# Kernel optimization log

Measured on AMD Instinct MI355X. Metric: run time of the kernel, lower is better.

Reference implementation:

```python
import math
import jax, jax.numpy as jnp
from jax import lax

D_MODEL = 1024
BATCH = 32
SEQ = 256
DEPTH = 4
DEC_BATCH = 4
DEC_SEQ = 4096

GRID_W = 64
N_MIXERS = 3
N_SSD = (DEPTH + 2) // 3
N_HY = (DEPTH + 1) // 3
N_LRU = DEPTH // 3
ALPHA = (2.0 * DEPTH) ** 0.25
BETA = (8.0 * DEPTH) ** -0.25
LN_EPS = 1e-5
RMS_EPS = 1e-5

SSD_INNER = 2 * D_MODEL
SSD_HEADDIM = 64
SSD_HEADS = SSD_INNER // SSD_HEADDIM
SSD_GROUPS = 8
SSD_STATE = 128
SSD_CONV = 4
SSD_CHUNK = 128
SSD_XBC = SSD_INNER + 2 * SSD_GROUPS * SSD_STATE
SSD_PROJ = SSD_INNER + SSD_XBC + 2 * SSD_HEADS

HY_WIDTH = D_MODEL
HY_ORDER = 2
HY_SHORT = 3
HY_BANDS = 16
HY_EMB = 2 * HY_BANDS + 1
HY_FFN = 64
HY_FAST_DECAY = 0.3
HY_SLOW_DECAY = 1.5
HY_TARGET = 1e-2

LRU_WIDTH = D_MODEL
LRU_BLOCKS = 4
LRU_BLOCK = LRU_WIDTH // LRU_BLOCKS
LRU_CONV = 4
LRU_C = 8.0


f32 = jnp.float32


def layer_norm(x, g, b):
    xf = x.astype(f32)
    mu = jnp.mean(xf, -1, keepdims=True)
    var = jnp.mean(jnp.square(xf - mu), -1, keepdims=True)
    return ((xf - mu) * lax.rsqrt(var + LN_EPS) * g + b).astype(x.dtype)


def rms_norm(x, g):
    xf = x.astype(f32)
    return (xf * lax.rsqrt(jnp.mean(xf * xf, -1, keepdims=True) + RMS_EPS) * g).astype(x.dtype)


def dw_conv(x, w, b):
    K = w.shape[0]
    left = (K - 1) // 2
    right = K - 1 - left
    L = x.shape[1]
    xp = jnp.pad(x, ((0, 0), (left, right), (0, 0)))
    out = xp[:, 0:L] * w[0]
    for k in range(1, K):
        out = out + xp[:, k:k + L] * w[k]
    return out + b


def modulation(cond, w, b):
    m = jax.nn.silu(cond) @ w + b
    shift, scale, gate = jnp.split(m, 3, axis=-1)
    return shift[:, None], scale[:, None], gate[:, None]


def to_col_major(x):
    b, L, C = x.shape
    rows = L // GRID_W
    return x.reshape(b, rows, GRID_W, C).transpose(0, 2, 1, 3).reshape(b, L, C)


def from_col_major(x):
    b, L, C = x.shape
    rows = L // GRID_W
    return x.reshape(b, GRID_W, rows, C).transpose(0, 2, 1, 3).reshape(b, L, C)


def flip(t):
    return jnp.flip(t, axis=1)


def ssd_scan(x, dt, A, B, C, h0):
    b, L, H, P = x.shape
    G, N = B.shape[2], B.shape[3]
    Hg = H // G
    Q = SSD_CHUNK
    nc = L // Q
    xc = x.reshape(b, nc, Q, G, Hg, P)
    dtc = dt.reshape(b, nc, Q, G, Hg)
    Bc = B.reshape(b, nc, Q, G, N)
    Cc = C.reshape(b, nc, Q, G, N)
    acum = jnp.cumsum(dtc * A.reshape(G, Hg), axis=2)
    xdt = xc * dtc[..., None]
    seg = acum[:, :, :, None] - acum[:, :, None]
    mask = jnp.tril(jnp.ones((Q, Q), dtype=bool))[:, :, None, None]
    decay = jnp.exp(jnp.where(mask, seg, -jnp.inf))
    scores = jnp.einsum('bcign,bcjgn->bcijg', Cc, Bc)
    y_diag = jnp.einsum('bcijg,bcijgh,bcjghp->bcighp', scores, decay, xdt)
    decay_end = jnp.exp(acum[:, :, -1:] - acum)
    states = jnp.einsum('bcqgn,bcqgh,bcqghp->bcghpn', Bc, decay_end, xdt).astype(f32)
    chunk_decay = jnp.exp(acum[:, :, -1])

    def step(h, inp):
        s, d = inp
        return h * d[..., None, None] + s, h

    h0g = h0.astype(f32).reshape(b, G, Hg, P, N)
    h_last, h_prev = lax.scan(step, h0g, (jnp.swapaxes(states, 0, 1), jnp.swapaxes(chunk_decay, 0, 1)))
    h_prev = jnp.swapaxes(h_prev, 0, 1)
    y_off = jnp.einsum('bcqgn,bcghpn,bcqgh->bcqghp', Cc, h_prev, jnp.exp(acum))
    y = (y_diag + y_off).reshape(b, L, H, P)
    return y, h_last.reshape(b, H, P, N)


def ssd_mixer(h, in_w, conv_w, conv_b, dt_bias, a_log, d_skip, norm_g, out_w, h0_f, h0_b):
    b, L, _ = h.shape
    proj = h @ in_w
    z, xbc, dt_raw = jnp.split(proj, [SSD_INNER, SSD_INNER + SSD_XBC], axis=-1)
    xbc = jax.nn.silu(dw_conv(xbc, conv_w, conv_b))
    xs, Bm, Cm = jnp.split(xbc, [SSD_INNER, SSD_INNER + SSD_GROUPS * SSD_STATE], axis=-1)
    xs = xs.reshape(b, L, SSD_HEADS, SSD_HEADDIM)
    Bm = Bm.reshape(b, L, SSD_GROUPS, SSD_STATE)
    Cm = Cm.reshape(b, L, SSD_GROUPS, SSD_STATE)
    dt = jax.nn.softplus(dt_raw.astype(f32).reshape(b, L, 2, SSD_HEADS) + dt_bias.astype(f32))
    A = -jnp.exp(a_log.astype(f32))
    y_f, hf = ssd_scan(xs, dt[:, :, 0], A[0], Bm, Cm, h0_f)
    y_b, hb = ssd_scan(flip(xs), flip(dt[:, :, 1]), A[1], flip(Bm), flip(Cm), h0_b)
    y = y_f + flip(y_b) + xs * d_skip[:, None]
    y = y.reshape(b, L, SSD_INNER) * jax.nn.silu(z)
    y = rms_norm(y, norm_g)
    return (y @ out_w).astype(h.dtype), hf, hb


def hyena_filters(L, f_w1, f_b1, f_w2, f_b2, f_w3, f_freq):
    t = jnp.arange(L, dtype=f32) / L
    w = 2.0 * math.pi * jnp.arange(L, dtype=f32) / L
    fr = jnp.linspace(1e-4, HY_BANDS - 1, HY_BANDS, dtype=f32)
    ang = w[:, None] * fr
    z = jnp.concatenate([t[:, None], jnp.cos(ang), jnp.sin(ang)], axis=-1)
    hdn = jnp.sin(f_freq[0] * (z @ f_w1 + f_b1))
    hdn = jnp.sin(f_freq[1] * (hdn @ f_w2 + f_b2))
    k = (hdn @ f_w3).reshape(L, HY_ORDER, 2, HY_WIDTH)
    max_decay = math.log(HY_TARGET) / HY_FAST_DECAY
    min_decay = math.log(HY_TARGET) / HY_SLOW_DECAY
    deltas = jnp.linspace(min_decay, max_decay, HY_WIDTH, dtype=f32)
    window = jnp.exp(-t[:, None] * jnp.abs(deltas))
    k = k * window[:, None, None, :]
    return k / jnp.sum(jnp.abs(k), axis=(0, 2), keepdims=True)


def long_conv_bidir(u, k_fwd, k_bwd, bias):
    L = u.shape[1]
    n = 2 * L
    k_full = jnp.concatenate([k_fwd, jnp.zeros_like(k_fwd[:1]), jnp.flip(k_bwd[1:], axis=0)], axis=0)
    uf = jnp.fft.rfft(u.astype(f32), n=n, axis=1)
    kf = jnp.fft.rfft(k_full.astype(f32), n=n, axis=0)
    y = jnp.fft.irfft(uf * kf[None], n=n, axis=1)[:, :L]
    return (y + u * bias).astype(u.dtype)


def hyena_mixer(h, in_w, conv_w, conv_b, f_w1, f_b1, f_w2, f_b2, f_w3, f_freq, f_bias, out_w):
    L = h.shape[1]
    proj = h @ in_w
    vx, z = jnp.split(proj, [3 * HY_WIDTH], axis=-1)
    vx = dw_conv(vx, conv_w, conv_b)
    v, x1, x2 = jnp.split(vx, 3, axis=-1)
    k = hyena_filters(L, f_w1, f_b1, f_w2, f_b2, f_w3, f_freq)
    u = v
    for o, g in enumerate((x1, x2)):
        u = g * long_conv_bidir(u, k[:, o, 0], k[:, o, 1], f_bias[o])
    y = u * jax.nn.silu(z)
    return (y @ out_w).astype(h.dtype)


def linear_scan(a, bx, h0):
    def combine(l, r):
        a_l, b_l = l
        a_r, b_r = r
        return a_l * a_r, a_r * b_l + b_r
    a_cum, b_cum = lax.associative_scan(combine, (a, bx), axis=1)
    hs = a_cum * h0.astype(f32)[:, None] + b_cum
    return hs, hs[:, -1]


def rglru_mixer(h, in_w, conv_w, conv_b, gate_w, gate_b, a_param, out_w, h0_f, h0_b):
    b, L, _ = h.shape
    xr, z = jnp.split(h @ in_w, 2, axis=-1)
    xr = dw_conv(xr, conv_w, conv_b)
    xblk = xr.reshape(b, L, LRU_BLOCKS, LRU_BLOCK)
    gates = jnp.einsum('blnk,dgnkj->dgblnj', xblk, gate_w).reshape(2, 2, b, L, LRU_WIDTH)
    gates = jax.nn.sigmoid((gates + gate_b[:, :, None, None, :]).astype(f32))
    r, i = gates[:, 0], gates[:, 1]
    log_a = -LRU_C * r * jax.nn.softplus(-a_param.astype(f32))[:, None, None]
    a = jnp.exp(log_a)
    mult = jnp.sqrt(jnp.maximum(-jnp.expm1(2.0 * log_a), 0.0))
    bx = mult * i * xr.astype(f32)[None]
    y_f, hf = linear_scan(a[0], bx[0], h0_f)
    y_b, hb = linear_scan(flip(a[1]), flip(bx[1]), h0_b)
    y = (y_f + flip(y_b)) * jax.nn.silu(z)
    return (y @ out_w).astype(h.dtype), hf, hb


def setup_inputs(seed: int = 0) -> dict:
    key = jax.random.key(seed)
    ks = iter(jax.random.split(key, 48))

    def nrm(shape, scale):
        return jax.random.normal(next(ks), shape, f32) * scale

    def gain(shape):
        return 1.0 + nrm(shape, 0.02)

    D = D_MODEL
    dt0 = jnp.exp(jax.random.uniform(next(ks), (N_SSD, 2, SSD_HEADS), f32, math.log(1e-3), math.log(1e-1)))
    a0 = jax.random.uniform(next(ks), (N_LRU, 2, LRU_WIDTH), f32, 0.9, 0.999)
    return {
        'x_prompt': nrm((BATCH, SEQ, D), 1.0),
        'x_sample': nrm((DEC_BATCH, DEC_SEQ, D), 1.0),
        'state_ssd': nrm((DEC_BATCH, N_SSD, 2, SSD_HEADS, SSD_HEADDIM, SSD_STATE), 0.5),
        'state_lru': nrm((DEC_BATCH, N_LRU, 2, LRU_WIDTH), 0.5),
        'c': nrm((DEC_BATCH, D), 1.0),
        'c_ctx': nrm((D,), 1.0),
        'mod_w': nrm((DEPTH, D, 3 * D), 0.3 * D ** -0.5),
        'mod_b': nrm((DEPTH, 3 * D), 0.02),
        'ln_g': gain((DEPTH, D)),
        'ln_b': nrm((DEPTH, D), 0.02),
        'ssd_in_w': nrm((N_SSD, D, SSD_PROJ), D ** -0.5),
        'ssd_conv_w': nrm((N_SSD, SSD_CONV, SSD_XBC), SSD_CONV ** -0.5),
        'ssd_conv_b': nrm((N_SSD, SSD_XBC), 0.02),
        'ssd_dt_bias': dt0 + jnp.log(-jnp.expm1(-dt0)),
        'ssd_a_log': jnp.log(jax.random.uniform(next(ks), (N_SSD, 2, SSD_HEADS), f32, 1.0, 16.0)),
        'ssd_d': gain((N_SSD, SSD_HEADS)),
        'ssd_norm_g': gain((N_SSD, SSD_INNER)),
        'ssd_out_w': nrm((N_SSD, SSD_INNER, D), BETA * SSD_INNER ** -0.5),
        'hy_in_w': nrm((N_HY, D, 4 * HY_WIDTH), D ** -0.5),
        'hy_conv_w': nrm((N_HY, HY_SHORT, 3 * HY_WIDTH), HY_SHORT ** -0.5),
        'hy_conv_b': nrm((N_HY, 3 * HY_WIDTH), 0.02),
        'hy_f_w1': nrm((N_HY, HY_EMB, HY_FFN), HY_EMB ** -0.5),
        'hy_f_b1': nrm((N_HY, HY_FFN), 0.02),
        'hy_f_w2': nrm((N_HY, HY_FFN, HY_FFN), HY_FFN ** -0.5),
        'hy_f_b2': nrm((N_HY, HY_FFN), 0.02),
        'hy_f_w3': nrm((N_HY, HY_FFN, HY_ORDER * 2 * HY_WIDTH), HY_FFN ** -0.5),
        'hy_f_freq': gain((N_HY, 2, HY_FFN)),
        'hy_f_bias': nrm((N_HY, HY_ORDER, HY_WIDTH), 0.5),
        'hy_out_w': nrm((N_HY, HY_WIDTH, D), BETA * HY_WIDTH ** -0.5),
        'lru_in_w': nrm((N_LRU, D, 2 * LRU_WIDTH), D ** -0.5),
        'lru_conv_w': nrm((N_LRU, LRU_CONV, LRU_WIDTH), LRU_CONV ** -0.5),
        'lru_conv_b': nrm((N_LRU, LRU_WIDTH), 0.02),
        'lru_gate_w': nrm((N_LRU, 2, 2, LRU_BLOCKS, LRU_BLOCK, LRU_BLOCK), LRU_BLOCK ** -0.5),
        'lru_gate_b': nrm((N_LRU, 2, 2, LRU_WIDTH), 0.02),
        'lru_a_param': jnp.log(a0) - jnp.log1p(-a0),
        'lru_out_w': nrm((N_LRU, LRU_WIDTH, D), BETA * LRU_WIDTH ** -0.5),
    }


def reference(x_prompt, x_sample, state_ssd, state_lru, c, c_ctx, mod_w, mod_b, ln_g, ln_b,
# ... rest of the reference not shown
```

## Files before the change

### kernel.hip

```cpp
#include <hip/hip_runtime.h>
#include <hip/hip_bf16.h>
#include <hip/hip_cooperative_groups.h>
#include <stdint.h>
#include <cstdio>
namespace cg = cooperative_groups;

typedef unsigned short bf16_t;
typedef __attribute__((ext_vector_type(8))) short bf16x8;
typedef __attribute__((ext_vector_type(16))) float f32x16;
typedef __attribute__((ext_vector_type(4))) unsigned int u32x4;
typedef __attribute__((ext_vector_type(2))) unsigned int u32x2;
typedef __attribute__((ext_vector_type(4))) float f32x4;
typedef float f32x4_t __attribute__((ext_vector_type(4)));
typedef float f32x2_t __attribute__((ext_vector_type(2)));

#define T_CTX 8192
#define T_ALL 24576
#define DM 1024
#define NTHR 256
#define SMEM_BYTES 69632
#define WG_THREADS 512
#define WG_SMEM 162304
#define ALPHA_RES 1.6817928305074290f
#define LN_EPS 1e-5f
// ... 666 lines not shown
  }
  PG8_WAIT_V(0);
  if (wr == 0) PG8_BAR;
  PG8_BAR;
#undef PG8_SA
#undef PG8_SB
#undef PG8_STAGE
#undef PG8_LDA
#undef PG8_LDB
#undef PG8_MMA
#undef PG8_WAIT_V
#undef PG8_WAIT_L
#undef PG8_BAR
#undef PG8_SCHED
#undef PG8_APTR
#undef PG8_BPTR
}

struct EpiBf16 {
  static constexpr bool PERM = true;
  bf16_t* O; size_t ldc;
  __device__ __forceinline__ void operator()(const f32x4 (&acc)[2][2][4][2], const Unit& u, int wr, int wc, int fr, int fq) const {
    const int row0 = u.pm * BM + wr * 64 + fr, col0 = u.pn * BM + wc * 32 + 8 * fq;
#pragma unroll
    for (int ai = 0; ai < 2; ++ai)
#pragma unroll
      for (int m = 0; m < 4; ++m) {
        bf16_t* rowp = O + (size_t)(row0 + ai * HALF + m * 16) * ldc + col0;
#pragma unroll
        for (int bj = 0; bj < 2; ++bj) {
          const f32x4 v0 = acc[ai][bj][m][0], v1 = acc[ai][bj][m][1];
          u32x4 w; w.x = pack2(v0[0], v0[1]); w.y = pack2(v0[2], v0[3]); w.z = pack2(v1[0], v1[1]); w.w = pack2(v1[2], v1[3]);
          *(u32x4*)(rowp + bj * HALF) = w;
        }
      }
  }
};
struct EpiSsdIn {
  static constexpr bool PERM = true;
  bf16_t* z; bf16_t* xbc; float* dt; const float* dt_bias;
  __device__ __forceinline__ void operator()(const f32x4 (&acc)[2][2][4][2], const Unit& u, int wr, int wc, int fr, int fq) const {
    const int row0 = u.pm * BM + wr * 64 + fr, colt = u.pn * BM + wc * 32 + 8 * fq;
    if (u.pn < 24) {
      bf16_t* base = u.pn < 8 ? z : xbc; const size_t ldc = u.pn < 8 ? 2048 : 4096; const int col0 = u.pn < 8 ? colt : colt - 2048;
#pragma unroll
      for (int ai = 0; ai < 2; ++ai)
#pragma unroll
        for (int m = 0; m < 4; ++m) {
          bf16_t* rowp = base + (size_t)(row0 + ai * HALF + m * 16) * ldc + col0;
#pragma unroll
          for (int bj = 0; bj < 2; ++bj) {
            const f32x4 v0 = acc[ai][bj][m][0], v1 = acc[ai][bj][m][1];
            u32x4 w; w.x = pack2(v0[0], v0[1]); w.y = pack2(v0[2], v0[3]); w.z = pack2(v1[0], v1[1]); w.w = pack2(v1[2], v1[3]);
            *(u32x4*)(rowp + bj * HALF) = w;
          }
        }
    } else {
      const int c0 = wc * 32 + 8 * fq;
      if (c0 < 64) {
#pragma unroll
        for (int ai = 0; ai < 2; ++ai)
#pragma unroll
          for (int m = 0; m < 4; ++m) {
            float* rowp = dt + (size_t)(row0 + ai * HALF + m * 16) * 64 + c0;
#pragma unroll
            for (int n = 0; n < 2; ++n) {
              const f32x4 v = acc[ai][0][m][n];
              f32x4 o;
#pragma unroll
              for (int e = 0; e < 4; ++e) o[e] = softplusf(v[e] + dt_bias[c0 + 4 * n + e]);
              *(f32x4*)(rowp + 4 * n) = o;
            }
          }
      }
    }
  }
};
struct EpiOut {
  static constexpr bool PERM = true;
  bf16_t* res; const float* modv_layer; const float* rstd; bf16_t* part2;
  __device__ __forceinline__ void operator()(const f32x4 (&acc)[2][2][4][2], const Unit& u, int wr, int wc, int fr, int fq) const {
    const int row0 = u.pm * BM + wr * 64 + fr, col0 = u.pn * BM + wc * 32 + 8 * fq;
    const bool second = u.part == 2;
#pragma unroll
    for (int ai = 0; ai < 2; ++ai)
#pragma unroll
      for (int m = 0; m < 4; ++m) {
        const int row = row0 + ai * HALF + m * 16;
        const int mrow = row < T_CTX ? 0 : 1 + ((row - T_CTX) >> 12);
        const float rs = rstd ? rstd[row] : 1.f;
        const float* gp = modv_layer + (size_t)mrow * 3072 + 2048 + col0;
        bf16_t* rowp = second ? part2 + (size_t)(row - 16384) * DM + col0 : res + (size_t)row * DM + col0;
#pragma unroll
        for (int bj = 0; bj < 2; ++bj) {
          const f32x4 g0 = *(const f32x4*)(gp + bj * HALF), g1 = *(const f32x4*)(gp + bj * HALF + 4);
          u32x4 xw = {0u, 0u, 0u, 0u};
          if (!second) xw = *(const u32x4*)(rowp + bj * HALF);
          const float al = second ? 0.f : ALPHA_RES;
          const f32x4 v0 = acc[ai][bj][m][0], v1 = acc[ai][bj][m][1];
          u32x4 o;
          o.x = pack2(al * bflo(xw.x) + g0.x * (v0[0] * rs), al * bfhi(xw.x) + g0.y * (v0[1] * rs));
          o.y = pack2(al * bflo(xw.y) + g0.z * (v0[2] * rs), al * bfhi(xw.y) + g0.w * (v0[3] * rs));
          o.z = pack2(al * bflo(xw.z) + g1.x * (v1[0] * rs), al * bfhi(xw.z) + g1.y * (v1[1] * rs));
          o.w = pack2(al * bflo(xw.w) + g1.z * (v1[2] * rs), al * bfhi(xw.w) + g1.w * (v1[3] * rs));
          *(u32x4*)(rowp + bj * HALF) = o;
        }
      }
  }
};
struct EpiLruGate {
  static constexpr bool PERM = true;
  bf16_t* gates; const float* gate_b; const bf16_t* xc; const float* a_param;
  __device__ __forceinline__ void operator()(const f32x4 (&acc)[2][2][4][2], const Unit& u, int wr, int wc, int fr, int fq) const {
    const int nb = u.pn >> 2, dir = (u.pn >> 1) & 1, half = u.pn & 1;
    const int row0 = u.pm * BM + wr * 64 + fr, ch0 = nb * 256 + half * 128 + wc * 32 + 8 * fq;
    float br[8], bi[8], sp[8];
#pragma unroll
    for (int e = 0; e < 8; ++e) {
      br[e] = gate_b[(2 * dir) * 1024 + ch0 + e]; bi[e] = gate_b[(2 * dir + 1) * 1024 + ch0 + e];
      sp[e] = -8.f * softplusf(-a_param[dir * 1024 + ch0 + e]);
    }
#pragma unroll
    for (int ai = 0; ai < 2; ++ai)
#pragma unroll
      for (int m = 0; m < 4; ++m) {
        const size_t ro = (size_t)(row0 + ai * HALF + m * 16) * 1024 + ch0;
        const u32x4 xv = *(const u32x4*)(xc + ro);
        const float x[8] = {bflo(xv.x), bfhi(xv.x), bflo(xv.y), bfhi(xv.y), bflo(xv.z), bfhi(xv.z), bflo(xv.w), bfhi(xv.w)};
        float la[8], bx[8];
#pragma unroll
        for (int e = 0; e < 8; ++e) {
          const float e1 = 1.f + __expf(-fminf(fmaxf(acc[ai][0][m][e >> 2][e & 3] + br[e], -30.f), 30.f));
          const float e2 = 1.f + __expf(-fminf(fmaxf(acc[ai][1][m][e >> 2][e & 3] + bi[e], -30.f), 30.f));
          const float q = __builtin_amdgcn_rcpf(e1 * e2);
          la[e] = (q * e2) * sp[e];
          bx[e] = (q * e1) * x[e];
        }
        u32x4 w0, w1;
        w0.x = pack2(la[0], la[1]); w0.y = pack2(la[2], la[3]); w0.z = pack2(la[4], la[5]); w0.w = pack2(la[6], la[7]);
        w1.x = pack2(bx[0], bx[1]); w1.y = pack2(bx[2], bx[3]); w1.z = pack2(bx[4], bx[5]); w1.w = pack2(bx[6], bx[7]);
        *(u32x4*)(gates + (size_t)(2 * dir) * T_ALL * 1024 + ro) = w0;
        *(u32x4*)(gates + (size_t)(2 * dir + 1) * T_ALL * 1024 + ro) = w1;
      }
  }
};
}

template <int KW, bool SILU>
__device__ __forceinline__ void phase_dwconv(const bf16_t* __restrict__ src, int ld_src, bf16_t* __restrict__ dst, int ld_dst, int CH,
                             const float* __restrict__ w, const float* __restrict__ b, bool colmajor, int bid, int nblk, int cxw) {
  const int tidx = opaque_tid(cxw);
  const int cpr = CH / 8;
  const size_t total = (size_t)T_ALL * cpr;
  float wreg[KW][8], breg[8]; int wc0 = -1;
  for (size_t idx = (size_t)bid * NTHR + tidx; idx < total; idx += (size_t)nblk * NTHR) {
    int tok = (int)(idx / cpr), c0 = (int)(idx % cpr) * 8;
    if (c0 != wc0) {
      wc0 = c0;
#pragma unroll
      for (int e = 0; e < 8; ++e) breg[e] = b[c0 + e];
#pragma unroll
      for (int k = 0; k < KW; ++k)
#pragma unroll
        for (int e = 0; e < 8; ++e) wreg[k][e] = w[(size_t)k * CH + c0 + e];
    }
    TokInfo ti = tokinfo(tok);
    bool cm = colmajor && ti.s >= 32;
    int pos = seqpos2off(ti.l, cm);
    float acc[8];
#pragma unroll
    for (int e = 0; e < 8; ++e) acc[e] = breg[e];
#pragma unroll
    for (int k = 0; k < KW; ++k) {
      int pp = pos + k - 1;
      if (pp < 0 || pp >= ti.L) continue;
      int tk = ti.base + seqpos2off(pp, cm);
      u32x4 xv = *(const u32x4*)(src + (size_t)tk * ld_src + c0);
      const float* wk = wreg[k];
      acc[0] += wk[0] * bflo(xv.x); acc[1] += wk[1] * bfhi(xv.x);
      acc[2] += wk[2] * bflo(xv.y); acc[3] += wk[3] * bfhi(xv.y);
      acc[4] += wk[4] * bflo(xv.z); acc[5] += wk[5] * bfhi(xv.z);
      acc[6] += wk[6] * bflo(xv.w); acc[7] += wk[7] * bfhi(xv.w);
    }
    if (SILU) {
#pragma unroll
      for (int e = 0; e < 8; ++e) acc[e] = siluf(acc[e]);
    }
    u32x4 o;
    o.x = pack2(acc[0], acc[1]); o.y = pack2(acc[2], acc[3]); o.z = pack2(acc[4], acc[5]); o.w = pack2(acc[6], acc[7]);
    *(u32x4*)(dst + (size_t)tok * ld_dst + c0) = o;
  }
}

__device__ __forceinline__ void phase_ssd_conv(const Params& p, int slot, bool colmajor, int bid, int nblk, unsigned char* smem, unsigned* wg_bar, int cxw) {
  const int tid = opaque_tid(cxw);
  VB_DECL(wg_bar);
  const bf16_t* raw = (const bf16_t*)(p.scratch + SC_SSD_XBC);
  bf16_t* out = (bf16_t*)(p.scratch + SC_SSD_XBCC);
  bf16_t* XT = (bf16_t*)(p.scratch + SC_SSD_XT);
  bf16_t* BT = (bf16_t*)(p.scratch + SC_SSD_BT);
  bf16_t* BF = (bf16_t*)(p.scratch + SC_SSD_BF);
  bf16_t* CF = (bf16_t*)(p.scratch + SC_SSD_CF);
  const float* cw = p.ssd_conv_w + (size_t)slot * 4 * 4096;
  const float* cb = p.ssd_conv_b + slot * 4096;
  bf16_t* tl = (bf16_t*)smem;
  bf16_t* rt = tl + 64 * 72;
  const int rr = tid >> 2, cpart = tid & 3;
  const int NITEMS = 384 * 64;
  u32x4 pre[2][3];
#define CONV_PREFETCH(SET, ITEM) do { const int it_ = (ITEM); const int ptile_ = it_ >> 6, ct_ = it_ & 63; \
    const TokInfo ti_ = tokinfo(ptile_ * 64); const bool cm_ = colmajor && ti_.s >= 32; \
    _Pragma("unroll") for (int i_ = 0; i_ < 3; ++i_) { const int q_ = tid + i_ * 256; const int row_ = q_ >> 3, c8_ = (q_ & 7) * 8; \
      const int pp_ = ti_.l - 1 + row_; u32x4 v_ = {0u, 0u, 0u, 0u}; \
      if (row_ < 67 && pp_ >= 0 && pp_ < ti_.L) v_ = *(const u32x4*)(raw + (size_t)(ti_.base + seqpos2off(pp_, cm_)) * 4096 + ct_ * 64 + c8_); \
      pre[SET][i_] = v_; } } while (0)
  if (bid < NITEMS) CONV_PREFETCH(0, bid);
  if (bid + nblk < NITEMS) CONV_PREFETCH(1, bid + nblk);
  {
    const int lane_ = tid & 63, w_ = cxw & 3, r_ = lane_ & 31, hh_ = lane_ >> 5, ti_ = w_ >> 1, tj_ = w_ & 1;
// ... 168 lines not shown
      const float* h0 = p.state_ssd + ((((size_t)(s - 32) * 2 + slot) * 2 + dir) * 32 + h) * 8192 + (size_t)pcol * 128;
#pragma unroll
      for (int t2 = 0; t2 < 2; ++t2)
#pragma unroll
        for (int qd = 0; qd < 4; ++qd) {
          f32x4 v = *(const f32x4*)(h0 + 32 * (2 * it + t2) + 8 * qd + 4 * hh);
          hacc[t2][4 * qd] = v.x; hacc[t2][4 * qd + 1] = v.y; hacc[t2][4 * qd + 2] = v.z; hacc[t2][4 * qd + 3] = v.w;
        }
    } else {
#pragma unroll
      for (int t2 = 0; t2 < 2; ++t2)
#pragma unroll
        for (int e = 0; e < 16; ++e) hacc[t2][e] = 0.f;
    }
#define SCAN_PTOK(c) (base + 64 * (dir ? nchunks - 1 - (c) : (c)))
#define SCAN_DMA_DTX(pt0) do { \
      _Pragma("unroll") for (int i_ = 0; i_ < 2; ++i_) { \
        const bf16_t* src_ = XT + (size_t)(h * 64 + 16 * w + 8 * i_ + (lane >> 3)) * T_ALL + (pt0) + (lane & 7) * 8; \
        __builtin_amdgcn_global_load_lds((const unsigned*)src_, (PG8_LAS unsigned*)((unsigned char*)sXd + (16 * w + 8 * i_) * 128), 16, 0, 0); } \
      { const int tok_ = base + seqpos2off((pt0) - base + lane, cm); \
        const float* dsrc_ = dtb + (size_t)tok_ * 64 + dir * 32 + h; \
        __builtin_amdgcn_global_load_lds((const unsigned*)dsrc_, (PG8_LAS unsigned*)sDt, 4, 0, 0); } } while (0)
#define SCAN_DMA(pt0) do { \
      _Pragma("unroll") for (int i_ = 0; i_ < 6; ++i_) { const int q_ = cxw + 8 * (i_ & 1); \
        const bf16_t* src_; \
        if (i_ < 4) src_ = (i_ < 2 ? CF : BF) + ((((size_t)((pt0) >> 5) + (q_ >> 3)) * 8 + g) * 8 + (q_ & 7)) * 512 + lane * 8; \
        else src_ = BT + ((((size_t)((pt0) >> 4) + (q_ >> 2)) * 8 + g) * 4 + (q_ & 3)) * 512 + lane * 8; \
        __builtin_amdgcn_global_load_lds((const unsigned*)src_, (PG8_LAS unsigned*)(wg_smem + SCAN_PRIV + (i_ >> 1) * 16384 + q_ * 1024), 16, 0, 0); } } while (0)
#define SCAN_WRITE_STATE() do { \
      _Pragma("unroll") for (int t2 = 0; t2 < 2; ++t2) _Pragma("unroll") for (int qd = 0; qd < 4; ++qd) { \
        u32x2 o_; o_.x = pack2(hacc[t2][4 * qd], hacc[t2][4 * qd + 1]); o_.y = pack2(hacc[t2][4 * qd + 2], hacc[t2][4 * qd + 3]); \
        *(u32x2*)(sH + pcol * SH_STRIDE + 32 * (2 * it + t2) + 8 * qd + 4 * hh) = o_; } } while (0)
    const bool need0 = dir == 0 ? true : (it == 0);
    const bool need1 = dir == 0 ? (it == 1) : true;
    __syncthreads();
    {
      const int p0 = SCAN_PTOK(0);
      SCAN_DMA_DTX(p0);
      SCAN_DMA(p0);
      SCAN_WRITE_STATE();
    }
#define SCAN_BAR_A() do { asm volatile("s_waitcnt vmcnt(6) lgkmcnt(0)" ::: "memory"); __builtin_amdgcn_s_barrier(); asm volatile("" ::: "memory"); } while (0)
#define SCAN_BAR_LDS() do { asm volatile("s_waitcnt lgkmcnt(0)" ::: "memory"); __builtin_amdgcn_s_barrier(); asm volatile("" ::: "memory"); } while (0)
#define SCAN_BAR_MEM() do { asm volatile("s_waitcnt vmcnt(0) lgkmcnt(0)" ::: "memory"); __builtin_amdgcn_s_barrier(); asm volatile("" ::: "memory"); } while (0)
    for (int ci = 0; ci < nchunks; ++ci) {
      const int cin = ci + 1 < nchunks ? ci + 1 : ci;
      const int ptokN = SCAN_PTOK(cin);
      SCAN_BAR_A();
      float decE, gfac;
      {
        const float dtv = sDt[lane];
        const float a_ = dtv * Aval;
        const float pre = wave_incl_scan(a_);
        const float cE = __int_as_float(__builtin_amdgcn_readlane(__float_as_int(pre), 63));
        const float c = dir == 0 ? pre : cE - pre + a_;
        myW[lane] = dtv; myW[64 + lane] = c; myW[128 + lane] = __expf(c); myW[192 + lane] = dtv * __expf(cE - c);
        decE = __expf(cE);
        const float cref = __int_as_float(__builtin_amdgcn_readlane(__float_as_int(c), dir == 0 ? 31 : 32));
        const bool is_col = dir == 0 ? (lane < 32) : (lane >= 32);
        gfac = is_col ? dtv * __expf(cref - c) : __expf(c - cref);
      }
#pragma unroll
      for (int i = 0; i < 2; ++i) {
        const int q = tid + i * 256, prow = q >> 3, j8 = (q & 7) * 8;
        const u32x4 raw = *(const u32x4*)(sXd + prow * 64 + j8);
        *(u32x4*)(sXr + prow * 72 + j8) = raw;
        f32x4 f0 = *(const f32x4*)(myW + 192 + j8), f1 = *(const f32x4*)(myW + 192 + j8 + 4);
        u32x4 sc;
        sc.x = pack2(bflo(raw.x) * f0.x, bfhi(raw.x) * f0.y); sc.y = pack2(bflo(raw.y) * f0.z, bfhi(raw.y) * f0.w);
        sc.z = pack2(bflo(raw.z) * f1.x, bfhi(raw.z) * f1.y); sc.w = pack2(bflo(raw.w) * f1.z, bfhi(raw.w) * f1.w);
        *(u32x4*)(sXs + prow * 72 + j8) = sc;
      }
      SCAN_BAR_MEM();
      myW[192 + lane] = gfac;
      if (ci > 0) {
        const int ptokP = SCAN_PTOK(ci - 1);
#pragma unroll
        for (int i = 0; i < 2; ++i) {
          const int q = tid + i * 256, yrow = q >> 3, c8 = (q & 7) * 8;
          *(u32x4*)(ybuf + ((size_t)dir * T_ALL + ptokP + yrow) * 2048 + h * 64 + c8) = *(const u32x4*)(sY + yrow * 64 + c8);
        }
      }
      SCAN_DMA_DTX(ptokN);
#pragma unroll
      for (int t2 = 0; t2 < 2; ++t2) {
#pragma unroll
        for (int e = 0; e < 16; ++e) hacc[t2][e] *= decE;
        const bf16_t* xs = sXs + pcol * 72 + 8 * hh;
#pragma unroll
        for (int kk = 0; kk < 4; ++kk)
          hacc[t2] = __builtin_amdgcn_mfma_f32_32x32x16_bf16(*(const bf16x8*)(sfT + (kk * 4 + 2 * it + t2) * 512 + lane * 8), *(const bf16x8*)(xs + 16 * kk), hacc[t2], 0, 0, 0);
      }
      bf16x8 cfr[8];
#pragma unroll
      for (int kk = 0; kk < 8; ++kk) cfr[kk] = *(const bf16x8*)(sfC + (it * 8 + kk) * 512 + lane * 8);
      f32x16 acc;
#pragma unroll
      for (int e = 0; e < 16; ++e) acc[e] = 0.f;
      {
        const bf16_t* hp = sH + pcol * SH_STRIDE + 8 * hh;
#pragma unroll
        for (int kk = 0; kk < 8; ++kk) acc = __builtin_amdgcn_mfma_f32_32x32x16_bf16(cfr[kk], *(const bf16x8*)(hp + 16 * kk), acc, 0, 0, 0);
      }
      f32x16 X[2];
#pragma unroll
      for (int jt = 0; jt < 2; ++jt) {
#pragma unroll
        for (int e = 0; e < 16; ++e) X[jt][e] = 0.f;
        if (jt == 0 ? need0 : need1) {
#pragma unroll
          for (int kk = 0; kk < 8; ++kk) X[jt] = __builtin_amdgcn_mfma_f32_32x32x16_bf16(*(const bf16x8*)(sfB + (jt * 8 + kk) * 512 + lane * 8), cfr[kk], X[jt], 0, 0, 0);
        }
      }
      SCAN_BAR_LDS();
      SCAN_DMA(ptokN);
      SCAN_WRITE_STATE();
#pragma unroll
      for (int qd = 0; qd < 4; ++qd) {
        f32x4 ec = *(const f32x4*)(myW + 128 + 32 * it + 8 * qd + 4 * hh);
        acc[4 * qd] *= ec.x; acc[4 * qd + 1] *= ec.y; acc[4 * qd + 2] *= ec.z; acc[4 * qd + 3] *= ec.w;
      }
      const int icol = 32 * it + r;
      const float ci_ = myW[64 + icol];
#pragma unroll
      for (int jt = 0; jt < 2; ++jt) {
        if (jt == 0 ? need0 : need1) {
          if (jt != it) {
            const float rowf = myW[192 + icol];
#pragma unroll
            for (int qd = 0; qd < 4; ++qd) {
              const f32x4 cf = *(const f32x4*)(myW + 192 + 32 * jt + 8 * qd + 4 * hh);
              X[jt][4 * qd] *= cf.x * rowf; X[jt][4 * qd + 1] *= cf.y * rowf; X[jt][4 * qd + 2] *= cf.z * rowf; X[jt][4 * qd + 3] *= cf.w * rowf;
            }
          } else {
#pragma unroll
          for (int qd = 0; qd < 4; ++qd) {
            const int j0 = 32 * jt + 8 * qd + 4 * hh;
            f32x4 cj = *(const f32x4*)(myW + 64 + j0), dj = *(const f32x4*)(myW + j0);
            float cjv[4] = {cj.x, cj.y, cj.z, cj.w}, djv[4] = {dj.x, dj.y, dj.z, dj.w};
#pragma unroll
            for (int u = 0; u < 4; ++u) {
              const int j = j0 + u;
              const bool ok = dir == 0 ? (j <= icol) : (j >= icol);
              const float m = __expf(ci_ - cjv[u]) * djv[u];
              X[jt][4 * qd + u] = ok ? X[jt][4 * qd + u] * m : 0.f;
            }
          }
          }
#pragma unroll
          for (int sk = 0; sk < 2; ++sk) {
            bf16x8 afr = pack8(X[jt][8 * sk], X[jt][8 * sk + 1], X[jt][8 * sk + 2], X[jt][8 * sk + 3], X[jt][8 * sk + 4], X[jt][8 * sk + 5], X[jt][8 * sk + 6], X[jt][8 * sk + 7]);
            const bf16_t* xp = sXr + pcol * 72 + 32 * jt + 16 * sk + 4 * hh;
            u32x2 lo = *(const u32x2*)xp, hi = *(const u32x2*)(xp + 8);
            u32x4 xv; xv.x = lo.x; xv.y = lo.y; xv.z = hi.x; xv.w = hi.y;
            acc = __builtin_amdgcn_mfma_f32_32x32x16_bf16(afr, __builtin_bit_cast(bf16x8, xv), acc, 0, 0, 0);
          }
        }
      }
      if (dir == 0) {
#pragma unroll
        for (int qd = 0; qd < 4; ++qd) {
          const u32x2 xw = *(const u32x2*)(sXr + pcol * 72 + 32 * it + 8 * qd + 4 * hh);
          acc[4 * qd] += dskip * bflo(xw.x); acc[4 * qd + 1] += dskip * bfhi(xw.x);
          acc[4 * qd + 2] += dskip * bflo(xw.y); acc[4 * qd + 3] += dskip * bfhi(xw.y);
        }
      }
      {
        bf16_t* yo = sY + (32 * it) * 64 + pcol;
#pragma unroll
        for (int e = 0; e < 16; ++e) yo[rowmap(e, hh) * 64] = f2bf(acc[e]);
      }
    }
    __syncthreads();
    {
      const int ptokP = SCAN_PTOK(nchunks - 1);
#pragma unroll
      for (int i = 0; i < 2; ++i) {
        const int q = tid + i * 256, yrow = q >> 3, c8 = (q & 7) * 8;
        *(u32x4*)(ybuf + ((size_t)dir * T_ALL + ptokP + yrow) * 2048 + h * 64 + c8) = *(const u32x4*)(sY + yrow * 64 + c8);
      }
    }
#undef SCAN_PTOK
#undef SCAN_DMA_DTX
#undef SCAN_DMA
#undef SCAN_WRITE_STATE
    if (s < 32) {
      float* ho = p.out_ssd + ((((size_t)s * 2 + slot) * 2 + dir) * 32 + h) * 8192 + (size_t)pcol * 128;
#pragma unroll
      for (int t2 = 0; t2 < 2; ++t2)
#pragma unroll
        for (int qd = 0; qd < 4; ++qd) {
          f32x4 v; v.x = hacc[t2][4 * qd]; v.y = hacc[t2][4 * qd + 1]; v.z = hacc[t2][4 * qd + 2]; v.w = hacc[t2][4 * qd + 3];
          *(f32x4*)(ho + 32 * (2 * it + t2) + 8 * qd + 4 * hh) = v;
        }
    }
    asm volatile("s_waitcnt vmcnt(0)" ::: "memory");
  }
}

__device__ __forceinline__ void phase_ssd_gate(const Params& p, int slot, int bid, int nblk, int cxw, int row0, int row1) {
  const int tidx = opaque_tid(cxw);
  bf16_t* zb = (bf16_t*)(p.scratch + SC_SSD_Z);
  const bf16_t* yfb = (const bf16_t*)(p.scratch + SC_SSD_XBC);
  const bf16_t* ybb = yfb + (size_t)T_ALL * 2048;
  const bf16_t* xbcc = (const bf16_t*)(p.scratch + SC_SSD_XBCC);
  int lane = tidx & 63, wv = cxw & 3;
  for (int row = row0 + bid * 4 + wv; row < row1; row += nblk * 4) {
    float ss = 0.f;
    TokInfo ti = tokinfo(row);
    const int prow = ti.base + seqpos2off(ti.l, slot == 1 && ti.s >= 32);
#pragma unroll
    for (int j = 0; j < 4; ++j) {
      int c0 = j * 512 + lane * 8;
      u32x4 zv = *(const u32x4*)(zb + (size_t)row * 2048 + c0);
      u32x4 fv = *(const u32x4*)(yfb + (size_t)prow * 2048 + c0);
      u32x4 bv = *(const u32x4*)(ybb + (size_t)prow * 2048 + c0);
      unsigned zw[4] = {zv.x, zv.y, zv.z, zv.w}, fw[4] = {fv.x, fv.y, fv.z, fv.w}, bw[4] = {bv.x, bv.y, bv.z, bv.w};
      unsigned ow[4];
#pragma unroll
      for (int e = 0; e < 4; ++e) {
        float y0 = (bflo(fw[e]) + bflo(bw[e])) * siluf(bflo(zw[e]));
        float y1 = (bfhi(fw[e]) + bfhi(bw[e])) * siluf(bfhi(zw[e]));
        ss += y0 * y0 + y1 * y1;
        ow[e] = pack2(y0, y1);
      }
      u32x4 o; o.x = ow[0]; o.y = ow[1]; o.z = ow[2]; o.w = ow[3];
      *(u32x4*)(zb + (size_t)row * 2048 + c0) = o;
    }
    ss = wave_sum(ss);
    if (lane == 0) p.rstd[row] = rsqrtf(ss * (1.f / 2048.f) + 1e-5f);
  }
}

#define HY_UOFF (32768 + 64)
template <int UNR>
__device__ __forceinline__ void hy_stage_conv(const Params& p, const bf16_t* __restrict__ row, int ch, bf16_t* dst, int dstStride, int dstPad,
                                              int nelem, int L, int tid) {
  const float w0 = p.hy_conv_w[ch], w1 = p.hy_conv_w[3072 + ch], w2 = p.hy_conv_w[2 * 3072 + ch], bb = p.hy_conv_b[ch];
  for (int q0 = tid; q0 < nelem / 8; q0 += UNR * NTHR) {
// ... 142 lines not shown
#undef LC_MMA
#undef LC_SEG
      }
      VB_SYNC();
      hy_stage_conv<2>(p, projT + (size_t)((1 + order) * 1024 + c) * T_ALL + tokbase, (1 + order) * 1024 + c, G, L, 0, nelem, L, tid);
      VB_SYNC();
      const float inv = __builtin_amdgcn_rcpf(order ? invs[1] : invs[0]);
      const float bias = order ? biases[1] : biases[0];
#pragma unroll
      for (int tt = 0; tt < 4; ++tt) {
        if (tt < TPW) {
#pragma unroll
          for (int qd = 0; qd < 4; ++qd) {
            const int t0 = 32 * Icol[tt] + 8 * qd + 4 * hh;
            bf16_t* up = U + bcol[tt] * US + PAD + t0;
            u32x2 uc = *(const u32x2*)up;
            u32x2 gg = *(const u32x2*)(G + bcol[tt] * L + t0);
            float r0 = (inv * acc[tt][4 * qd] + bias * bflo(uc.x)) * bflo(gg.x);
            float r1 = (inv * acc[tt][4 * qd + 1] + bias * bfhi(uc.x)) * bfhi(gg.x);
            float r2 = (inv * acc[tt][4 * qd + 2] + bias * bflo(uc.y)) * bflo(gg.y);
            float r3 = (inv * acc[tt][4 * qd + 3] + bias * bfhi(uc.y)) * bfhi(gg.y);
            if (order == 1) {
              const u32x2 zz = zpre[tt][qd];
              r0 *= siluf(bflo(zz.x)); r1 *= siluf(bfhi(zz.x)); r2 *= siluf(bflo(zz.y)); r3 *= siluf(bfhi(zz.y));
            }
            u32x2 ov; ov.x = pack2(r0, r1); ov.y = pack2(r2, r3);
            *(u32x2*)up = ov;
          }
        }
      }
      VB_SYNC();
    }
    for (int q = tid; q < nelem / 8; q += NTHR) {
      const int e0 = q * 8, b = e0 / L, t0 = e0 & (L - 1);
      *(u32x4*)(yT + (size_t)c * T_ALL + tokbase + e0) = *(const u32x4*)(U + b * US + PAD + t0);
    }
  }
}

__device__ __forceinline__ void phase_hy_transpose(const Params& p, int bid, int nblk, unsigned char* smem, unsigned* wg_bar, int cxw) {
  const int tid = opaque_tid(cxw);
  const bf16_t* yT = (const bf16_t*)(p.scratch + SC_HY_YT);
  bf16_t* yg = (bf16_t*)(p.scratch + SC_HY_YG);
  bf16_t* tl = (bf16_t*)smem;
  VB_DECL(wg_bar);
  const int NIT = 16 * (T_ALL / 64);
  u32x4 pre[2];
#define HT_PREFETCH(ITEM) do { const int it_ = (ITEM), cb_ = it_ & 15, tb_ = it_ >> 4; \
    _Pragma("unroll") for (int i_ = 0; i_ < 2; ++i_) { const int q_ = tid + i_ * 256, cr_ = q_ >> 3, t8_ = (q_ & 7) * 8; \
      pre[i_] = *(const u32x4*)(yT + (size_t)(cb_ * 64 + cr_) * T_ALL + tb_ * 64 + t8_); } } while (0)
  if (bid < NIT) HT_PREFETCH(bid);
  for (int item = bid; item < NIT; item += nblk) {
    const int cb = item & 15, tb = item >> 4;
    VB_SYNC();
#pragma unroll
    for (int i = 0; i < 2; ++i) {
      int q = tid + i * 256, cr = q >> 3, t8 = (q & 7) * 8;
      const u32x4 v = pre[i];
      unsigned wv[4] = {v.x, v.y, v.z, v.w};
#pragma unroll
      for (int e = 0; e < 4; ++e) {
        tl[(t8 + 2 * e) * 72 + cr] = (bf16_t)(wv[e] & 0xffffu);
        tl[(t8 + 2 * e + 1) * 72 + cr] = (bf16_t)(wv[e] >> 16);
      }
    }
    if (item + nblk < NIT) HT_PREFETCH(item + nblk);
    VB_SYNC();
#pragma unroll
    for (int i = 0; i < 2; ++i) {
      int q = tid + i * 256, tr = q >> 3, c8 = (q & 7) * 8;
      *(u32x4*)(yg + (size_t)(tb * 64 + tr) * 1024 + cb * 64 + c8) = *(const u32x4*)(tl + tr * 72 + c8);
    }
  }
#undef HT_PREFETCH
}

#define LRU_NCH 384
struct Lru4 { float af[4], bxf[4], ab[4], bxb[4]; };
__device__ __forceinline__ void lru_unpack4(u32x2 v, float (&o)[4]) { o[0] = bflo(v.x); o[1] = bfhi(v.x); o[2] = bflo(v.y); o[3] = bfhi(v.y); }
__device__ __forceinline__ void lru_row_f(const bf16_t* gates, size_t o, float (&af)[4], float (&bxf)[4]) {
  float la[4];
  lru_unpack4(*(const u32x2*)(gates + o), la); lru_unpack4(*(const u32x2*)(gates + (size_t)T_ALL * 1024 + o), bxf);
#pragma unroll
  for (int e = 0; e < 4; ++e) { af[e] = __expf(la[e]); bxf[e] *= sqrtf(fmaxf(1.f - af[e] * af[e], 0.f)); }
}
__device__ __forceinline__ void lru_row_b(const bf16_t* gates, size_t o, float (&ab)[4], float (&bxb)[4]) {
  float la[4];
  lru_unpack4(*(const u32x2*)(gates + (size_t)2 * T_ALL * 1024 + o), la); lru_unpack4(*(const u32x2*)(gates + (size_t)3 * T_ALL * 1024 + o), bxb);
#pragma unroll
  for (int e = 0; e < 4; ++e) { ab[e] = __expf(la[e]); bxb[e] *= sqrtf(fmaxf(1.f - ab[e] * ab[e], 0.f)); }
}
__device__ __forceinline__ void phase_lru_scan_agg(const Params& p, int bid, int nblk, unsigned char* smem, int cxw) {
  const int tidx = opaque_tid(cxw);
  const bf16_t* gates = (const bf16_t*)(p.scratch + SC_LRU_GATES);
  const bf16_t* xc = (const bf16_t*)(p.scratch + SC_LRU_XC);
  float* sagg = (float*)smem;
  const int sub = cxw & 3, cq = tidx & 63;
  for (int item = bid; item < LRU_NCH * 4; item += nblk) {
    const int chunk = item >> 2, cb = item & 3;
    const int c0 = cb * 256 + 4 * cq;
    const int tok0 = chunk * 64 + 16 * sub;
    float Af[4] = {1.f, 1.f, 1.f, 1.f}, hf[4] = {0.f, 0.f, 0.f, 0.f}, Pb[4] = {1.f, 1.f, 1.f, 1.f}, Bb[4] = {0.f, 0.f, 0.f, 0.f};
#pragma unroll 8
    for (int j = 0; j < 16; ++j) {
      const size_t o = (size_t)(tok0 + j) * 1024 + c0;
      float af[4], bxf[4], ab[4], bxb[4];
      lru_row_f(gates, o, af, bxf);
      lru_row_b(gates, o, ab, bxb);
#pragma unroll
      for (int e = 0; e < 4; ++e) { hf[e] = af[e] * hf[e] + bxf[e]; Af[e] *= af[e]; Bb[e] += bxb[e] * Pb[e]; Pb[e] *= ab[e]; }
    }
    {
      const size_t sc = (size_t)chunk * 4 + sub;
      float* gf = p.lru_sagg + (((size_t)0 * (LRU_NCH * 4) + sc) * 1024 + c0) * 2;
      float* gb = p.lru_sagg + (((size_t)1 * (LRU_NCH * 4) + sc) * 1024 + c0) * 2;
      f32x4 v0 = {Af[0], hf[0], Af[1], hf[1]}, v1 = {Af[2], hf[2], Af[3], hf[3]};
      f32x4 w0 = {Pb[0], Bb[0], Pb[1], Bb[1]}, w1 = {Pb[2], Bb[2], Pb[3], Bb[3]};
      *(f32x4*)gf = v0; *(f32x4*)(gf + 4) = v1; *(f32x4*)gb = w0; *(f32x4*)(gb + 4) = w1;
      __syncthreads();
      float* sl = sagg + (sub * 64 + cq) * 16;
      *(f32x4*)sl = v0; *(f32x4*)(sl + 4) = v1; *(f32x4*)(sl + 8) = w0; *(f32x4*)(sl + 12) = w1;
      __syncthreads();
    }
    if (sub == 0) {
      float A[4], B[4], P[4], Q[4];
#pragma unroll
      for (int e = 0; e < 4; ++e) { A[e] = 1.f; B[e] = 0.f; P[e] = 1.f; Q[e] = 0.f; }
#pragma unroll
      for (int s2 = 0; s2 < 4; ++s2) {
        const float* lf = sagg + (s2 * 64 + cq) * 16;
        const float* lb = sagg + ((3 - s2) * 64 + cq) * 16 + 8;
#pragma unroll
        for (int e = 0; e < 4; ++e) {
          const float a = lf[2 * e], b = lf[2 * e + 1];
          B[e] = a * B[e] + b; A[e] *= a;
          const float pb = lb[2 * e], qb = lb[2 * e + 1];
          Q[e] = pb * Q[e] + qb; P[e] *= pb;
        }
      }
      float* gf = p.lru_agg + (((size_t)0 * LRU_NCH + chunk) * 1024 + c0) * 2;
      float* gb = p.lru_agg + (((size_t)1 * LRU_NCH + chunk) * 1024 + c0) * 2;
      f32x4 v0 = {A[0], B[0], A[1], B[1]}, v1 = {A[2], B[2], A[3], B[3]}, w0 = {P[0], Q[0], P[1], Q[1]}, w1 = {P[2], Q[2], P[3], Q[3]};
      *(f32x4*)gf = v0; *(f32x4*)(gf + 4) = v1; *(f32x4*)gb = w0; *(f32x4*)(gb + 4) = w1;
    }
  }
}
__device__ __forceinline__ void phase_lru_scan_carry(const Params& p, int bid, int nblk, int cxw) {
  const int tidx = opaque_tid(cxw);
  for (int item = bid; item < 36 * 8; item += nblk) {
    int s = item >> 3, dir = (item >> 2) & 1, cb = item & 3;
    int c = cb * 256 + tidx;
    int nch = s < 32 ? 4 : 64;
    int ch0 = s < 32 ? s * 4 : 128 + (s - 32) * 64;
    float h = s < 32 ? 0.f : p.state_lru[((size_t)(s - 32) * 2 + dir) * 1024 + c];
    for (int k0 = 0; k0 < nch; k0 += 16) {
      f32x2_t ag[16];
#pragma unroll
      for (int u = 0; u < 16; ++u) {
        const int kk = k0 + u < nch ? k0 + u : nch - 1;
        const int chunk = dir ? ch0 + nch - 1 - kk : ch0 + kk;
        ag[u] = *(const f32x2_t*)(p.lru_agg + (((size_t)dir * LRU_NCH + chunk) * 1024 + c) * 2);
      }
#pragma unroll
      for (int u = 0; u < 16; ++u) {
        if (k0 + u < nch) {
          const int chunk = dir ? ch0 + nch - 1 - (k0 + u) : ch0 + k0 + u;
          p.lru_hin[((size_t)dir * LRU_NCH + chunk) * 1024 + c] = h; h = ag[u].x * h + ag[u].y;
        }
      }
    }
    if (s < 32) p.out_lru[((size_t)s * 2 + dir) * 1024 + c] = h;
  }
}
// ... 253 lines not shown
```

Measured before the change: 3.399 ms.

## Hoist SSD intra-chunk MFMAs before barrier, batch epilogue loads, precompute LRU input scale

```diff
diff --git a/kernel.hip b/kernel.hip
--- a/kernel.hip
+++ b/kernel.hip
@@ -772,30 +772,46 @@
   __device__ __forceinline__ void operator()(const f32x4 (&acc)[2][2][4][2], const Unit& u, int wr, int wc, int fr, int fq) const {
     const int row0 = u.pm * BM + wr * 64 + fr, col0 = u.pn * BM + wc * 32 + 8 * fq;
     const bool second = u.part == 2;
-#pragma unroll
-    for (int ai = 0; ai < 2; ++ai)
+    const float al = second ? 0.f : ALPHA_RES;
+    const int mrow = u.pm * BM < T_CTX ? 0 : 1 + ((u.pm * BM - T_CTX) >> 12);
+    f32x4 gv[2][2];
+#pragma unroll
+    for (int bj = 0; bj < 2; ++bj) {
+      const float* gp = modv_layer + (size_t)mrow * 3072 + 2048 + col0 + bj * HALF;
+      gv[bj][0] = *(const f32x4*)gp; gv[bj][1] = *(const f32x4*)(gp + 4);
+    }
+#pragma unroll
+    for (int ai = 0; ai < 2; ++ai) {
+      u32x4 xw[4][2]; float rs[4];
 #pragma unroll
       for (int m = 0; m < 4; ++m) {
         const int row = row0 + ai * HALF + m * 16;
-        const int mrow = row < T_CTX ? 0 : 1 + ((row - T_CTX) >> 12);
-        const float rs = rstd ? rstd[row] : 1.f;
-        const float* gp = modv_layer + (size_t)mrow * 3072 + 2048 + col0;
+        rs[m] = rstd ? rstd[row] : 1.f;
+#pragma unroll
+        for (int bj = 0; bj < 2; ++bj) {
+          xw[m][bj] = u32x4{0u, 0u, 0u, 0u};
+          if (!second) xw[m][bj] = *(const u32x4*)(res + (size_t)row * DM + col0 + bj * HALF);
+        }
+      }
+#pragma unroll
+      for (int m = 0; m < 4; ++m) {
+        const int row = row0 + ai * HALF + m * 16;
         bf16_t* rowp = second ? part2 + (size_t)(row - 16384) * DM + col0 : res + (size_t)row * DM + col0;
 #pragma unroll
         for (int bj = 0; bj < 2; ++bj) {
-          const f32x4 g0 = *(const f32x4*)(gp + bj * HALF), g1 = *(const f32x4*)(gp + bj * HALF + 4);
-          u32x4 xw = {0u, 0u, 0u, 0u};
-          if (!second) xw = *(const u32x4*)(rowp + bj * HALF);
-          const float al = second ? 0.f : ALPHA_RES;
+          const f32x4 g0 = gv[bj][0], g1 = gv[bj][1];
+          const u32x4 x = xw[m][bj];
           const f32x4 v0 = acc[ai][bj][m][0], v1 = acc[ai][bj][m][1];
+          const float r = rs[m];
           u32x4 o;
-          o.x = pack2(al * bflo(xw.x) + g0.x * (v0[0] * rs), al * bfhi(xw.x) + g0.y * (v0[1] * rs));
-          o.y = pack2(al * bflo(xw.y) + g0.z * (v0[2] * rs), al * bfhi(xw.y) + g0.w * (v0[3] * rs));
-          o.z = pack2(al * bflo(xw.z) + g1.x * (v1[0] * rs), al * bfhi(xw.z) + g1.y * (v1[1] * rs));
-          o.w = pack2(al * bflo(xw.w) + g1.z * (v1[2] * rs), al * bfhi(xw.w) + g1.w * (v1[3] * rs));
+          o.x = pack2(al * bflo(x.x) + g0.x * (v0[0] * r), al * bfhi(x.x) + g0.y * (v0[1] * r));
+          o.y = pack2(al * bflo(x.y) + g0.z * (v0[2] * r), al * bfhi(x.y) + g0.w * (v0[3] * r));
+          o.z = pack2(al * bflo(x.z) + g1.x * (v1[0] * r), al * bfhi(x.z) + g1.y * (v1[1] * r));
+          o.w = pack2(al * bflo(x.w) + g1.z * (v1[2] * r), al * bfhi(x.w) + g1.w * (v1[3] * r));
           *(u32x4*)(rowp + bj * HALF) = o;
         }
       }
+    }
   }
 };
 struct EpiLruGate {
@@ -810,12 +826,15 @@
       br[e] = gate_b[(2 * dir) * 1024 + ch0 + e]; bi[e] = gate_b[(2 * dir + 1) * 1024 + ch0 + e];
       sp[e] = -8.f * softplusf(-a_param[dir * 1024 + ch0 + e]);
     }
+    u32x4 xall[8];
+#pragma unroll
+    for (int i = 0; i < 8; ++i) xall[i] = *(const u32x4*)(xc + (size_t)(row0 + (i >> 2) * HALF + (i & 3) * 16) * 1024 + ch0);
 #pragma unroll
     for (int ai = 0; ai < 2; ++ai)
 #pragma unroll
       for (int m = 0; m < 4; ++m) {
         const size_t ro = (size_t)(row0 + ai * HALF + m * 16) * 1024 + ch0;
-        const u32x4 xv = *(const u32x4*)(xc + ro);
+        const u32x4 xv = xall[ai * 4 + m];
         const float x[8] = {bflo(xv.x), bfhi(xv.x), bflo(xv.y), bfhi(xv.y), bflo(xv.z), bfhi(xv.z), bflo(xv.w), bfhi(xv.w)};
         float la[8], bx[8];
 #pragma unroll
@@ -824,7 +843,7 @@
           const float e2 = 1.f + __expf(-fminf(fmaxf(acc[ai][1][m][e >> 2][e & 3] + bi[e], -30.f), 30.f));
           const float q = __builtin_amdgcn_rcpf(e1 * e2);
           la[e] = (q * e2) * sp[e];
-          bx[e] = (q * e1) * x[e];
+          bx[e] = __builtin_amdgcn_sqrtf(fmaxf(1.f - __expf(2.f * la[e]), 0.f)) * (q * e1) * x[e];
         }
         u32x4 w0, w1;
         w0.x = pack2(la[0], la[1]); w0.y = pack2(la[2], la[3]); w0.z = pack2(la[4], la[5]); w0.w = pack2(la[6], la[7]);
@@ -1159,6 +1178,22 @@
         }
       }
       SCAN_DMA_DTX(ptokN);
+      bf16x8 cfr[8];
+#pragma unroll
+      for (int kk = 0; kk < 8; ++kk) cfr[kk] = *(const bf16x8*)(sfC + (it * 8 + kk) * 512 + lane * 8);
+      const bool needo = dir == 0 ? (it == 1) : (it == 0);
+      const int jo = 1 - it;
+      f32x16 Xd, Xo;
+#pragma unroll
+      for (int e = 0; e < 16; ++e) { Xd[e] = 0.f; Xo[e] = 0.f; }
+#pragma unroll
+      for (int kk = 0; kk < 8; ++kk) Xd = __builtin_amdgcn_mfma_f32_32x32x16_bf16(*(const bf16x8*)(sfB + (it * 8 + kk) * 512 + lane * 8), cfr[kk], Xd, 0, 0, 0);
+      if (needo) {
+#pragma unroll
+        for (int kk = 0; kk < 8; ++kk) Xo = __builtin_amdgcn_mfma_f32_32x32x16_bf16(*(const bf16x8*)(sfB + (jo * 8 + kk) * 512 + lane * 8), cfr[kk], Xo, 0, 0, 0);
+      }
+      const int icol = 32 * it + r;
+      const float ci_ = myW[64 + icol];
 #pragma unroll
       for (int t2 = 0; t2 < 2; ++t2) {
 #pragma unroll
@@ -1168,9 +1203,6 @@
         for (int kk = 0; kk < 4; ++kk)
           hacc[t2] = __builtin_amdgcn_mfma_f32_32x32x16_bf16(*(const bf16x8*)(sfT + (kk * 4 + 2 * it + t2) * 512 + lane * 8), *(const bf16x8*)(xs + 16 * kk), hacc[t2], 0, 0, 0);
       }
-      bf16x8 cfr[8];
-#pragma unroll
-      for (int kk = 0; kk < 8; ++kk) cfr[kk] = *(const bf16x8*)(sfC + (it * 8 + kk) * 512 + lane * 8);
       f32x16 acc;
 #pragma unroll
       for (int e = 0; e < 16; ++e) acc[e] = 0.f;
@@ -1179,16 +1211,34 @@
 #pragma unroll
         for (int kk = 0; kk < 8; ++kk) acc = __builtin_amdgcn_mfma_f32_32x32x16_bf16(cfr[kk], *(const bf16x8*)(hp + 16 * kk), acc, 0, 0, 0);
       }
-      f32x16 X[2];
-#pragma unroll
-      for (int jt = 0; jt < 2; ++jt) {
-#pragma unroll
-        for (int e = 0; e < 16; ++e) X[jt][e] = 0.f;
-        if (jt == 0 ? need0 : need1) {
-#pragma unroll
-          for (int kk = 0; kk < 8; ++kk) X[jt] = __builtin_amdgcn_mfma_f32_32x32x16_bf16(*(const bf16x8*)(sfB + (jt * 8 + kk) * 512 + lane * 8), cfr[kk], X[jt], 0, 0, 0);
-        }
-      }
+#pragma unroll
+      for (int qd = 0; qd < 4; ++qd) {
+        const int j0 = 32 * it + 8 * qd + 4 * hh;
+        f32x4 cj = *(const f32x4*)(myW + 64 + j0), dj = *(const f32x4*)(myW + j0);
+        float cjv[4] = {cj.x, cj.y, cj.z, cj.w}, djv[4] = {dj.x, dj.y, dj.z, dj.w};
+#pragma unroll
+        for (int u = 0; u < 4; ++u) {
+          const int j = j0 + u;
+          const bool ok = dir == 0 ? (j <= icol) : (j >= icol);
+          const float m = __expf(ci_ - cjv[u]) * djv[u];
+          Xd[4 * qd + u] = ok ? Xd[4 * qd + u] * m : 0.f;
+        }
+      }
+      bf16x8 afd[2], afo[2];
+#pragma unroll
+      for (int sk = 0; sk < 2; ++sk)
+        afd[sk] = pack8(Xd[8 * sk], Xd[8 * sk + 1], Xd[8 * sk + 2], Xd[8 * sk + 3], Xd[8 * sk + 4], Xd[8 * sk + 5], Xd[8 * sk + 6], Xd[8 * sk + 7]);
+      if (needo) {
+        const float rowf = myW[192 + icol];
+#pragma unroll
+        for (int qd = 0; qd < 4; ++qd) {
+          const f32x4 cf = *(const f32x4*)(myW + 192 + 32 * jo + 8 * qd + 4 * hh);
+          Xo[4 * qd] *= cf.x * rowf; Xo[4 * qd + 1] *= cf.y * rowf; Xo[4 * qd + 2] *= cf.z * rowf; Xo[4 * qd + 3] *= cf.w * rowf;
+        }
+      }
+#pragma unroll
+      for (int sk = 0; sk < 2; ++sk)
+        afo[sk] = pack8(Xo[8 * sk], Xo[8 * sk + 1], Xo[8 * sk + 2], Xo[8 * sk + 3], Xo[8 * sk + 4], Xo[8 * sk + 5], Xo[8 * sk + 6], Xo[8 * sk + 7]);
       SCAN_BAR_LDS();
       SCAN_DMA(ptokN);
       SCAN_WRITE_STATE();
@@ -1197,41 +1247,20 @@
         f32x4 ec = *(const f32x4*)(myW + 128 + 32 * it + 8 * qd + 4 * hh);
         acc[4 * qd] *= ec.x; acc[4 * qd + 1] *= ec.y; acc[4 * qd + 2] *= ec.z; acc[4 * qd + 3] *= ec.w;
       }
-      const int icol = 32 * it + r;
-      const float ci_ = myW[64 + icol];
-#pragma unroll
-      for (int jt = 0; jt < 2; ++jt) {
-        if (jt == 0 ? need0 : need1) {
-          if (jt != it) {
-            const float rowf = myW[192 + icol];
-#pragma unroll
-            for (int qd = 0; qd < 4; ++qd) {
-              const f32x4 cf = *(const f32x4*)(myW + 192 + 32 * jt + 8 * qd + 4 * hh);
-              X[jt][4 * qd] *= cf.x * rowf; X[jt][4 * qd + 1] *= cf.y * rowf; X[jt][4 * qd + 2] *= cf.z * rowf; X[jt][4 * qd + 3] *= cf.w * rowf;
-            }
-          } else {
-#pragma unroll
-          for (int qd = 0; qd < 4; ++qd) {
-            const int j0 = 32 * jt + 8 * qd + 4 * hh;
-            f32x4 cj = *(const f32x4*)(myW + 64 + j0), dj = *(const f32x4*)(myW + j0);
-            float cjv[4] = {cj.x, cj.y, cj.z, cj.w}, djv[4] = {dj.x, dj.y, dj.z, dj.w};
-#pragma unroll
-            for (int u = 0; u < 4; ++u) {
-              const int j = j0 + u;
-              const bool ok = dir == 0 ? (j <= icol) : (j >= icol);
-              const float m = __expf(ci_ - cjv[u]) * djv[u];
-              X[jt][4 * qd + u] = ok ? X[jt][4 * qd + u] * m : 0.f;
-            }
-          }
-          }
-#pragma unroll
-          for (int sk = 0; sk < 2; ++sk) {
-            bf16x8 afr = pack8(X[jt][8 * sk], X[jt][8 * sk + 1], X[jt][8 * sk + 2], X[jt][8 * sk + 3], X[jt][8 * sk + 4], X[jt][8 * sk + 5], X[jt][8 * sk + 6], X[jt][8 * sk + 7]);
-            const bf16_t* xp = sXr + pcol * 72 + 32 * jt + 16 * sk + 4 * hh;
-            u32x2 lo = *(const u32x2*)xp, hi = *(const u32x2*)(xp + 8);
-            u32x4 xv; xv.x = lo.x; xv.y = lo.y; xv.z = hi.x; xv.w = hi.y;
-            acc = __builtin_amdgcn_mfma_f32_32x32x16_bf16(afr, __builtin_bit_cast(bf16x8, xv), acc, 0, 0, 0);
-          }
+#pragma unroll
+      for (int sk = 0; sk < 2; ++sk) {
+        const bf16_t* xp = sXr + pcol * 72 + 32 * it + 16 * sk + 4 * hh;
+        u32x2 lo = *(const u32x2*)xp, hi = *(const u32x2*)(xp + 8);
+        u32x4 xv; xv.x = lo.x; xv.y = lo.y; xv.z = hi.x; xv.w = hi.y;
+        acc = __builtin_amdgcn_mfma_f32_32x32x16_bf16(afd[sk], __builtin_bit_cast(bf16x8, xv), acc, 0, 0, 0);
+      }
+      if (needo) {
+#pragma unroll
+        for (int sk = 0; sk < 2; ++sk) {
+          const bf16_t* xp = sXr + pcol * 72 + 32 * jo + 16 * sk + 4 * hh;
+          u32x2 lo = *(const u32x2*)xp, hi = *(const u32x2*)(xp + 8);
+          u32x4 xv; xv.x = lo.x; xv.y = lo.y; xv.z = hi.x; xv.w = hi.y;
+          acc = __builtin_amdgcn_mfma_f32_32x32x16_bf16(afo[sk], __builtin_bit_cast(bf16x8, xv), acc, 0, 0, 0);
         }
       }
       if (dir == 0) {
@@ -1540,13 +1569,13 @@
   float la[4];
   lru_unpack4(*(const u32x2*)(gates + o), la); lru_unpack4(*(const u32x2*)(gates + (size_t)T_ALL * 1024 + o), bxf);
 #pragma unroll
-  for (int e = 0; e < 4; ++e) { af[e] = __expf(la[e]); bxf[e] *= sqrtf(fmaxf(1.f - af[e] * af[e], 0.f)); }
+  for (int e = 0; e < 4; ++e) af[e] = __expf(la[e]);
 }
 __device__ __forceinline__ void lru_row_b(const bf16_t* gates, size_t o, float (&ab)[4], float (&bxb)[4]) {
   float la[4];
   lru_unpack4(*(const u32x2*)(gates + (size_t)2 * T_ALL * 1024 + o), la); lru_unpack4(*(const u32x2*)(gates + (size_t)3 * T_ALL * 1024 + o), bxb);
 #pragma unroll
-  for (int e = 0; e < 4; ++e) { ab[e] = __expf(la[e]); bxb[e] *= sqrtf(fmaxf(1.f - ab[e] * ab[e], 0.f)); }
+  for (int e = 0; e < 4; ++e) ab[e] = __expf(la[e]);
 }
 __device__ __forceinline__ void phase_lru_scan_agg(const Params& p, int bid, int nblk, unsigned char* smem, int cxw) {
   const int tidx = opaque_tid(cxw);
```

Result: faster. 3.213 ms (median of 2 runs) (-5.5%).
